# Kernel tuning notes

Hardware: AMD Instinct MI355X
Metric: run time of the kernel (lower is better)

## Reference

```python
"""Hybrid bidirectional encoder trunk: 2 layers of parallel head-group token mixing.

Each layer: adaLN-modulated RMSNorm -> ONE combined input projection whose columns are
partitioned among four mixers (Fourier / 2-D neighbourhood attention / bidirectional
retention / Conformer convolution), each with its own SiLU gate path -> concatenation
over head groups -> ONE output projection -> adaLN gate -> residual add. Final RMSNorm.

Inputs:  x (BATCH, SEQ, D_MODEL) float32, c (BATCH, D_MODEL) float32, plus per-layer
         parameters stacked along a leading DEPTH axis.
Output:  (BATCH, SEQ, D_MODEL)
"""
import jax, jax.numpy as jnp
from jax import lax

D_MODEL = 2048
BATCH = 2
SEQ = 4096
DEPTH = 2

GRID_W = 64
D_MIX = D_MODEL
N_MIXERS = 4
D_GROUP = D_MIX // N_MIXERS
HEAD_DIM = 64
N_NA_HEADS = D_GROUP // HEAD_DIM
N_RET_HEADS = D_GROUP // HEAD_DIM
N_FFT_GROUPS = 4
FFT_GROUP_DIM = D_GROUP // N_FFT_GROUPS
NA_KH_MAX = 8
NA_KW = 16
RET_CHUNK = 128
CONV_WIDTH = 31
ROPE_BASE = 10000.0
EPS = 1e-6
N_IN_PIECES = 13
D_IN = N_IN_PIECES * D_GROUP


def _rmsnorm(x, g):
    xf = x.astype(jnp.float32)
    ms = jnp.mean(xf * xf, axis=-1, keepdims=True)
    return (xf * lax.rsqrt(ms + EPS)).astype(x.dtype) * g


def _fourier_mix(u, w_fft):
    """FNet mixing: Re(2-D DFT over (positions, channels of each 128-wide group)), then linear map."""
    B, S, _ = u.shape
    uf = u.astype(jnp.float32).reshape(B, S, N_FFT_GROUPS, FFT_GROUP_DIM)
    y = jnp.real(jnp.fft.fft2(uf, axes=(1, 3), norm="ortho"))
    return y.reshape(B, S, D_GROUP).astype(u.dtype) @ w_fft


def _neighbourhood_attention(q, k, v, rel_bias):
    """2-D neighbourhood attention over the (ROWS, GRID_W) grid.
    q, k, v: (B, S, D_GROUP); rel_bias: (H, 2*NA_KH_MAX-1, 2*NA_KW-1).
    Key/value rows are gathered per query grid row; the column window is a band."""
    B, S, _ = q.shape
    rows = S // GRID_W
    kh = min(NA_KH_MAX, rows)

    def grid(t):
        return t.reshape(B, rows, GRID_W, N_NA_HEADS, HEAD_DIM)

    qg = grid(q) * (HEAD_DIM ** -0.5)
    kg, vg = grid(k), grid(v)
    r = jnp.arange(rows)
    row_start = jnp.clip(r - kh // 2, 0, rows - kh)
    key_rows = row_start[:, None] + jnp.arange(kh)[None, :]
    kb = kg[:, key_rows]
    vb = vg[:, key_rows]
    col = jnp.arange(GRID_W)
    col_start = jnp.clip(col - NA_KW // 2, 0, GRID_W - NA_KW)
    rel_c = col[None, :] - col_start[:, None]
    col_in = (rel_c >= 0) & (rel_c < NA_KW)
    dc = col[None, :] - col[:, None]
    dr = key_rows - r[:, None]
    bias = rel_bias[:, (dr + NA_KH_MAX - 1)[:, :, None, None],
                    jnp.clip(dc + NA_KW - 1, 0, 2 * NA_KW - 2)[None, None]]
    bias = bias.transpose(0, 1, 3, 2, 4)
    s = jnp.einsum('brqhd,brakhd->bhrqak', qg, kb).astype(jnp.float32)
    s = s + bias[None].astype(jnp.float32)
    s = jnp.where(col_in[:, None, :], s, -jnp.inf)
    p = jax.nn.softmax(s.reshape(B, N_NA_HEADS, rows, GRID_W, kh * GRID_W), axis=-1)
    p = p.reshape(B, N_NA_HEADS, rows, GRID_W, kh, GRID_W).astype(v.dtype)
    o = jnp.einsum('bhrqak,brakhd->brqhd', p, vb)
    return o.reshape(B, S, D_GROUP)


def _rotary(t):
    """Rotary relative-position rotation for retention q/k. t: (B, H, S, Dh) float32."""
    S = t.shape[2]
    half = HEAD_DIM // 2
    inv = ROPE_BASE ** (-jnp.arange(half, dtype=jnp.float32) / half)
    ang = jnp.arange(S, dtype=jnp.float32)[:, None] * inv[None, :]
    cos, sin = jnp.cos(ang), jnp.sin(ang)
    t1, t2 = t[..., :half], t[..., half:]
    return jnp.concatenate([t1 * cos - t2 * sin, t1 * sin + t2 * cos], axis=-1)


def _retention_direction(q, k, v, log_gamma, include_diag):
    """Chunkwise-recurrent retention in one direction. q,k,v: (B,H,S,Dh) f32; log_gamma: (H,)."""
    B, H, S, Dh = q.shape
    C = RET_CHUNK
    n = S // C
    qc = q.reshape(B, H, n, C, Dh)
    kc = k.reshape(B, H, n, C, Dh)
    vc = v.reshape(B, H, n, C, Dh)
    idx = jnp.arange(C, dtype=jnp.float32)
    diff = idx[:, None] - idx[None, :]
    mask = (diff >= 0) if include_diag else (diff > 0)
    lg = log_gamma[:, None, None]
    d_intra = jnp.where(mask, jnp.exp(lg * jnp.where(mask, diff, 0.0)), 0.0)
    scores = jnp.einsum('bhnid,bhnjd->bhnij', qc, kc) * d_intra[None, :, None]
    o_intra = jnp.einsum('bhnij,bhnjd->bhnid', scores, vc)
    k_decay = jnp.exp(log_gamma[:, None] * (C - 1 - idx)[None, :])
    kv = jnp.einsum('bhnjd,bhnje->nbhde', kc * k_decay[None, :, None, :, None], vc)
    chunk_decay = jnp.exp(log_gamma * C)[None, :, None, None]

    def step(state, kv_n):
        return chunk_decay * state + kv_n, state

    _, prev = lax.scan(step, jnp.zeros((B, H, Dh, Dh), jnp.float32), kv)
    q_decay = jnp.exp(log_gamma[:, None] * (idx + 1.0)[None, :])
    o_cross = jnp.einsum('bhnid,nbhde->bhnie', qc * q_decay[None, :, None, :, None], prev)
    return (o_intra + o_cross).reshape(B, H, S, Dh)


def _retention(q, k, v, logit_fwd, logit_bwd):
    """Bidirectional multi-scale retention: forward scan (incl. diagonal) + backward scan
    (strictly later positions) with separate decays, then per-head RMSNorm."""
    B, S, _ = q.shape

    def heads(t):
        return t.astype(jnp.float32).reshape(B, S, N_RET_HEADS, HEAD_DIM).transpose(0, 2, 1, 3)

    qh = _rotary(heads(q)) * (HEAD_DIM ** -0.5)
    kh = _rotary(heads(k))
    vh = heads(v)
    lf = jax.nn.log_sigmoid(logit_fwd.astype(jnp.float32))
    lb = jax.nn.log_sigmoid(logit_bwd.astype(jnp.float32))
    fwd = _retention_direction(qh, kh, vh, lf, True)
    bwd = _retention_direction(qh[:, :, ::-1], kh[:, :, ::-1], vh[:, :, ::-1], lb, False)[:, :, ::-1]
    o = fwd + bwd
    o = o * lax.rsqrt(jnp.mean(o * o, axis=-1, keepdims=True) + EPS)
    return o.transpose(0, 2, 1, 3).reshape(B, S, D_GROUP).astype(q.dtype)


def _conformer_conv(a, b, conv_w, conv_b, ln_g, ln_b, w_pw):
    """GLU -> centred depthwise conv (width 31) -> LayerNorm over channels -> swish -> pointwise."""
    u = a * jax.nn.sigmoid(b)
    y = lax.conv_general_dilated(
        u, conv_w[:, None, :].astype(u.dtype), window_strides=(1,),
        padding=[(CONV_WIDTH // 2, CONV_WIDTH // 2)],
        dimension_numbers=('NWC', 'WIO', 'NWC'), feature_group_count=D_GROUP) + conv_b
    yf = y.astype(jnp.float32)
    mu = jnp.mean(yf, axis=-1, keepdims=True)
    var = jnp.mean((yf - mu) ** 2, axis=-1, keepdims=True)
    y = ((yf - mu) * lax.rsqrt(var + EPS)).astype(u.dtype) * ln_g + ln_b
    return jax.nn.silu(y) @ w_pw


def setup_inputs(seed: int = 0) -> dict:
    key = jax.random.key(seed)
    ks = jax.random.split(key, 17)
    f32 = jnp.float32
    nrm = lambda k, shape, s: jax.random.normal(k, shape, f32) * s
    gam = 1.0 - 2.0 ** (-5.0 - jnp.arange(N_RET_HEADS, dtype=f32))
    ret_logit0 = jnp.log(gam) - jnp.log1p(-gam)
    return {
        "x": nrm(ks[0], (BATCH, SEQ, D_MODEL), 1.0),
        "c": nrm(ks[1], (BATCH, D_MODEL), 1.0),
        "norm_g": 1.0 + nrm(ks[2], (DEPTH, D_MODEL), 0.01),
        "w_ada": nrm(ks[3], (DEPTH, D_MODEL, 3 * D_MODEL), 0.5 * D_MODEL ** -0.5),
        "b_ada": nrm(ks[4], (DEPTH, 3 * D_MODEL), 0.01),
        "w_in": nrm(ks[5], (DEPTH, D_MODEL, D_IN), D_MODEL ** -0.5),
        "w_fft": nrm(ks[6], (DEPTH, D_GROUP, D_GROUP), D_GROUP ** -0.5),
        "na_rel_bias": nrm(ks[7], (DEPTH, N_NA_HEADS, 2 * NA_KH_MAX - 1, 2 * NA_KW - 1), 0.02),
        "ret_logit_fwd": ret_logit0[None] + nrm(ks[8], (DEPTH, N_RET_HEADS), 0.01),
        "ret_logit_bwd": ret_logit0[None] + nrm(ks[9], (DEPTH, N_RET_HEADS), 0.01),
        "conv_w": nrm(ks[10], (DEPTH, CONV_WIDTH, D_GROUP), CONV_WIDTH ** -0.5),
        "conv_b": nrm(ks[11], (DEPTH, D_GROUP), 0.01),
        "conv_ln_g": 1.0 + nrm(ks[12], (DEPTH, D_GROUP), 0.01),
        "conv_ln_b": nrm(ks[13], (DEPTH, D_GROUP), 0.01),
        "conv_w_pw": nrm(ks[14], (DEPTH, D_GROUP, D_GROUP), D_GROUP ** -0.5),
        "w_out": nrm(ks[15], (DEPTH, D_MIX, D_MODEL), D_MIX ** -0.5),
        "final_g": 1.0 + nrm(ks[16], (D_MODEL,), 0.01),
    }


def reference(x, c, norm_g, w_ada, b_ada, w_in, w_fft, na_rel_bias, ret_logit_fwd, ret_logit_bwd,
              conv_w, conv_b, conv_ln_g, conv_ln_b, conv_w_pw, w_out, final_g):
    c_act = jax.nn.silu(c)
    for l in range(DEPTH):
        mod = c_act @ w_ada[l] + b_ada[l]
        shift, scale, gate = jnp.split(mod, 3, axis=-1)
        h = _rmsnorm(x, norm_g[l]) * (1.0 + scale[:, None, :]) + shift[:, None, :]
        z = h @ w_in[l]
        (f_x, f_g, na_q, na_k, na_v, na_g, r_q, r_k, r_v, r_g,
         cv_a, cv_b, cv_g) = jnp.split(z, N_IN_PIECES, axis=-1)
        o_fft = _fourier_mix(f_x, w_fft[l]) * jax.nn.silu(f_g)
        o_na = _neighbourhood_attention(na_q, na_k, na_v, na_rel_bias[l]) * jax.nn.silu(na_g)
        o_ret = _retention(r_q, r_k, r_v, ret_logit_fwd[l], ret_logit_bwd[l]) * jax.nn.silu(r_g)
        o_cv = _conformer_conv(cv_a, cv_b, conv_w[l], conv_b[l], conv_ln_g[l], conv_ln_b[l],
                               conv_w_pw[l]) * jax.nn.silu(cv_g)
        y = jnp.concatenate([o_fft, o_na, o_ret, o_cv], axis=-1) @ w_out[l]
        x = x + gate[:, None, :] * y
    return _rmsnorm(x, final_g)
```

## Files before the change

### kernel.hip

```cpp
#include <hip/hip_runtime.h>
#include <hip/hip_cooperative_groups.h>
#include <cstdio>
#include <cstdint>
namespace cg = cooperative_groups;

#ifndef ONE_LAUNCH
#define ONE_LAUNCH 1
#endif

__device__ __forceinline__ int obid() { int b = (int)blockIdx.x; asm volatile("" : "+s"(b)); return b; }
__device__ __forceinline__ int otid() { int t; asm volatile("v_mov_b32 %0, %1" : "=v"(t) : "v"(threadIdx.x)); return t; }
namespace pg8 {
#define PG8_LAS __attribute__((address_space(3)))
typedef unsigned short bf16_t;
typedef short bf16x8 __attribute__((ext_vector_type(8)));
typedef float f32x4 __attribute__((ext_vector_type(4)));
typedef unsigned u32x4 __attribute__((ext_vector_type(4)));
constexpr int BM = 256, BK = 64, HALF = 128, HTB = HALF * BK * 2, STAGE_BYTES = 8 * HTB, NXCD = 8, WGM = 8;

__host__ __device__ __forceinline__ int lds_byte(int r, int c) { const int st = (r >> 4) * 2 + (c >> 5), rr = r & 15, cc = c & 31, ob = rr * 64 + cc * 2; return st * 1024 + (ob ^ (((ob >> 9) & 1) << 5)); }
__host__ __device__ __forceinline__ void stage_rc(int b, int& R, int& C) { const int st = b / 1024, sb = b % 1024, swz = sb ^ (((sb >> 9) & 1) << 5); R = (st >> 1) * 16 + swz / 64; C = (st & 1) * 32 + (swz % 64) / 2; }
__host__ __device__ __forceinline__ int perm32(int rho) { const int n = rho >> 4, i = rho & 15; return 8 * (i >> 2) + 4 * n + (i & 3); }

struct Unit { int pm, pn, aux, pad; const char* A; const char* B; };
// ... 24 lines not shown
    const size_t hA = (size_t)HALF * g.lda * 2, hB = (size_t)HALF * g.ldb * 2;
    const unsigned ldsw = (unsigned)wid * 1024u;
    const int aoff = lds_byte(wr * 64 + fr, fq * 8), boff = lds_byte(wc * 32 + fr, fq * 8);
#define PG8_SA(b, h) (((b) * 2 + (h)) * HTB)
#define PG8_SB(b, h) ((4 + (b) * 2 + (h)) * HTB)
#define PG8_STAGE(bufoff, gbase, voff) do { _Pragma("unroll") for (int _i = 0; _i < 2; ++_i) \
        __builtin_amdgcn_global_load_lds((const unsigned*)((const char*)(gbase) + (voff)[_i]), (PG8_LAS unsigned*)(lds + (bufoff) + ldsw + _i * 8192), 16, 0, 0); } while (0)
#define PG8_LDA(dst, b, h) do { _Pragma("unroll") for (int m = 0; m < 4; ++m) _Pragma("unroll") for (int k = 0; k < 2; ++k) dst[m][k] = *(const PG8_LAS bf16x8*)(lds + PG8_SA(b, h) + aoff + m * 2048 + k * 1024); } while (0)
#define PG8_LDB(dst, b, h) do { _Pragma("unroll") for (int n = 0; n < 2; ++n) _Pragma("unroll") for (int k = 0; k < 2; ++k) dst[n][k] = *(const PG8_LAS bf16x8*)(lds + PG8_SB(b, h) + boff + n * 2048 + k * 1024); } while (0)
#define PG8_MMA(ai, bj, At, Bt) do { __builtin_amdgcn_s_setprio(1); _Pragma("unroll") for (int m = 0; m < 4; ++m) _Pragma("unroll") for (int n = 0; n < 2; ++n) _Pragma("unroll") for (int k = 0; k < 2; ++k) \
        acc[ai][bj][m][n] = __builtin_amdgcn_mfma_f32_16x16x32_bf16(Bt[n][k], At[m][k], acc[ai][bj][m][n], 0, 0, 0); __builtin_amdgcn_s_setprio(0); } while (0)
#define PG8_WAIT_V(n) asm volatile("s_waitcnt vmcnt(" #n ")" ::: "memory")
#define PG8_WAIT_L(n) asm volatile("s_waitcnt lgkmcnt(" #n ")" ::: "memory")
#define PG8_BAR __builtin_amdgcn_s_barrier()
#define PG8_SCHED __builtin_amdgcn_sched_barrier(0)
    Unit cur, nxt; int ui = 0;
    if (!S.next(0, cur)) return;
    f32x4 acc[2][2][4][2];
#pragma unroll
    for (int a = 0; a < 2; ++a)
#pragma unroll
        for (int b = 0; b < 2; ++b)
#pragma unroll
            for (int m = 0; m < 4; ++m)
#pragma unroll
                for (int n = 0; n < 2; ++n) acc[a][b][m][n] = (f32x4){0.f, 0.f, 0.f, 0.f};
    bf16x8 At[4][2], B0[2][2], B1[2][2];
    const char* cA = cur.A; const char* cB = cur.B;
    PG8_STAGE(PG8_SB(0, 0), cB, voffB); PG8_STAGE(PG8_SB(0, 1), cB + hB, voffB); PG8_STAGE(PG8_SA(0, 0), cA, voffA); PG8_STAGE(PG8_SA(0, 1), cA + hA, voffA);
    if (wr == 1) PG8_BAR;
    PG8_WAIT_V(2); PG8_BAR;
    PG8_STAGE(PG8_SB(1, 0), cB + kstep, voffB); PG8_STAGE(PG8_SA(1, 0), cA + kstep, voffA); PG8_STAGE(PG8_SB(1, 1), cB + hB + kstep, voffB);
    PG8_WAIT_V(6); PG8_BAR;
    for (;;) {
        const bool has_next = S.next(ui + 1, nxt);
        const char* nA = has_next ? nxt.A : cA; const char* nB = has_next ? nxt.B : cB;
        for (int t = 0; t < nt; t += 2) {
            const bool last = (t == nt - 2);
            const char* a1 = cA + (size_t)(t + 1) * kstep;
            const char* a2 = last ? nA : cA + (size_t)(t + 2) * kstep; const char* b2 = last ? nB : cB + (size_t)(t + 2) * kstep;
            const char* a3 = a2 + kstep; const char* b3 = b2 + kstep;
            PG8_LDB(B0, 0, 0); PG8_LDB(B1, 0, 1); PG8_SCHED; PG8_LDA(At, 0, 0); PG8_STAGE(PG8_SA(1, 1), a1 + hA, voffA);
            PG8_WAIT_V(8); PG8_WAIT_L(0); PG8_BAR; PG8_MMA(0, 0, At, B0); PG8_MMA(0, 1, At, B1); PG8_BAR; PG8_SCHED;
            PG8_LDA(At, 0, 1); PG8_STAGE(PG8_SB(0, 0), b2, voffB); PG8_STAGE(PG8_SB(0, 1), b2 + hB, voffB); PG8_STAGE(PG8_SA(0, 0), a2, voffA);
            PG8_WAIT_V(8); PG8_WAIT_L(0); PG8_BAR; PG8_MMA(1, 0, At, B0); PG8_MMA(1, 1, At, B1); PG8_BAR; PG8_SCHED;
            PG8_LDB(B0, 1, 0); PG8_LDB(B1, 1, 1); PG8_SCHED; PG8_LDA(At, 1, 0); PG8_STAGE(PG8_SA(0, 1), a2 + hA, voffA);
            PG8_WAIT_V(8); PG8_WAIT_L(0); PG8_BAR; PG8_MMA(0, 0, At, B0); PG8_MMA(0, 1, At, B1); PG8_BAR; PG8_SCHED;
            PG8_LDA(At, 1, 1); PG8_STAGE(PG8_SB(1, 0), b3, voffB); PG8_STAGE(PG8_SB(1, 1), b3 + hB, voffB); PG8_STAGE(PG8_SA(1, 0), a3, voffA);
            PG8_WAIT_V(8); PG8_WAIT_L(0); PG8_BAR; PG8_MMA(1, 0, At, B0); PG8_MMA(1, 1, At, B1); PG8_BAR; PG8_SCHED;
        }
        if constexpr (ALIGN_EPI) { if (wr == 0) PG8_BAR; }
        E(acc, cur, wr, wc, fr, fq);
        if (!has_next) break;
#pragma unroll
        for (int a = 0; a < 2; ++a)
#pragma unroll
            for (int b = 0; b < 2; ++b)
#pragma unroll
                for (int m = 0; m < 4; ++m)
#pragma unroll
                    for (int n = 0; n < 2; ++n) acc[a][b][m][n] = (f32x4){0.f, 0.f, 0.f, 0.f};
        cur = nxt; cA = nA; cB = nB; ++ui;
        if constexpr (ALIGN_EPI) { if (wr == 1) PG8_BAR; }
    }
    PG8_WAIT_V(0);
    if constexpr (!ALIGN_EPI) { if (wr == 0) PG8_BAR; }
    PG8_BAR;
#undef PG8_SA
#undef PG8_SB
#undef PG8_STAGE
#undef PG8_LDA
#undef PG8_LDB
#undef PG8_MMA
#undef PG8_WAIT_V
#undef PG8_WAIT_L
#undef PG8_BAR
#undef PG8_SCHED
}
}

typedef unsigned short bf16;
typedef float f32x4 __attribute__((ext_vector_type(4)));
typedef unsigned u32x4 __attribute__((ext_vector_type(4)));
typedef unsigned u32x2 __attribute__((ext_vector_type(2)));
constexpr int NB = 2, SEQ = 4096, DM = 2048, MTOK = NB * SEQ, DIN = 6656, DG = 512, NL = 2;
constexpr int LDS_BYTES = 147456;
constexpr int NTHR = 512;

constexpr int WROWS = 7680;
constexpr size_t WS_WIN = 0;
constexpr size_t WS_WOUT = WS_WIN + (size_t)NL * WROWS * DM * 2;
constexpr size_t WS_WCS = WS_WOUT + (size_t)NL * DM * DM * 2;
constexpr size_t WS_WFXB = WS_WCS + (size_t)NL * 1024 * DG * 2;
constexpr size_t WS_WPW = WS_WFXB + (size_t)NL * DM * DG * 2;
constexpr size_t WS_DC = WS_WPW + (size_t)NL * DG * DG * 2;
constexpr size_t WS_DS = WS_DC + (size_t)2304 * 2048 * 2;
constexpr size_t WS_PQF = WS_DS + (size_t)2048 * 2048 * 2;
constexpr size_t WS_ROPE = WS_PQF + (size_t)NB * DG * 2 * 2048 * 2;
constexpr size_t WS_MOD = WS_ROPE + (size_t)SEQ * 32 * 8;
constexpr size_t WS_U = WS_MOD + 131072;
constexpr size_t WS_PART = WS_U + (size_t)MTOK * DM * 2;
constexpr size_t WS_Z = WS_U + (size_t)4 * MTOK * DG * 4;
constexpr size_t WS_PQT = WS_Z + (size_t)MTOK * DIN * 2;
constexpr size_t WS_CVH = WS_PQT + (size_t)NB * DG * 2 * SEQ * 2;
constexpr size_t WS_CAT = WS_CVH + (size_t)MTOK * DG * 2;
constexpr size_t WS_KV = WS_CAT + (size_t)MTOK * DM * 2;
constexpr size_t WS_BAR = WS_KV + (size_t)2 * NB * 8 * 32 * 4096 * 4;
constexpr size_t WS_END = WS_BAR + 16384;

struct Params {
    const float* x; const float* c; const float* norm_g; const float* w_ada; const float* b_ada; const float* w_in; const float* w_fft; const float* na_bias;
    const float* rl_f; const float* rl_b; const float* conv_w; const float* conv_b; const float* ln_g; const float* ln_b; const float* w_pw; const float* w_out; const float* final_g;
    float* out; unsigned char* ws; int ph_lo, ph_hi;
};

#if defined(__HIP_DEVICE_COMPILE__)
typedef const __attribute__((address_space(4))) Params* KParams;
__device__ __forceinline__ KParams kparams() { KParams k = (KParams)__builtin_amdgcn_kernarg_segment_ptr(); asm volatile("" : "+s"(k)); return k; }
#else
typedef const Params* KParams;
__device__ __forceinline__ KParams kparams() { return nullptr; }
#endif
__device__ __forceinline__ unsigned f2bf(float f) { unsigned u = __float_as_uint(f); return (u + 0x7fffu + ((u >> 16) & 1u)) >> 16; }
__device__ __forceinline__ unsigned pk2(float lo, float hi) { return f2bf(lo) | (f2bf(hi) << 16); }
__device__ __forceinline__ float bf2f(bf16 b) { return __uint_as_float((unsigned)b << 16); }
__device__ __forceinline__ float bflo(unsigned u) { return __uint_as_float(u << 16); }
__device__ __forceinline__ float bfhi(unsigned u) { return __uint_as_float(u & 0xffff0000u); }
__device__ __forceinline__ float silu_f(float v) { return v / (1.f + __expf(-v)); }
__device__ __forceinline__ float wave_sum(float v) {
#pragma unroll
    for (int o = 1; o < 64; o <<= 1) v += __shfl_xor(v, o);
    return v;
}
__device__ __forceinline__ float wave_max(float v) {
#pragma unroll
    for (int o = 1; o < 64; o <<= 1) v = fmaxf(v, __shfl_xor(v, o));
    return v;
}

struct SchedS {
    pg8::StaticOrder o; const char* A; const char* B; size_t ta, tb;
    __device__ __forceinline__ bool next(int i, pg8::Unit& u) const { if (!o.next(i, u)) return false; u.A = A + (size_t)u.pm * ta; u.B = B + (size_t)u.pn * tb; u.aux = 0; return true; }
};
__device__ __forceinline__ SchedS make_sched(const void* A, int lda, const void* B, int ldb, int M, int N, int shift = 0) {
    SchedS s; s.o.init(M, N, (int)gridDim.x, (int)((obid() + gridDim.x - shift) % gridDim.x)); s.A = (const char*)A; s.B = (const char*)B; s.ta = (size_t)256 * lda * 2; s.tb = (size_t)256 * ldb * 2; return s;
}
struct SchedZ {
    pg8::StaticOrder o; const char* A; const char* B; int late;
    __device__ __forceinline__ bool next(int i, pg8::Unit& u) const { if (!o.next(i, u)) return false; const int jn = u.pn;
        u.pn = late ? (jn < 2 ? 2 + jn : 22 + jn) : (jn < 20 ? jn + 4 : jn + 6);
        u.A = A + (size_t)u.pm * (256 * DM * 2); u.B = B + (size_t)u.pn * (256 * DM * 2); u.aux = 0; return true; }
};
struct SchedDFT {
    const char* DC; const char* DSn; const char* PQF; int G, c;
    __device__ __forceinline__ bool next(int i, pg8::Unit& u) const {
        if (c < 0) return false;
        const int L = __builtin_amdgcn_readfirstlane(i * G + c); if (L >= 68) return false;
        const int b = L / 34, t = L % 34, odd = (t >= 18) ? 1 : 0, tt = odd ? t - 18 : t; u.pm = tt >> 1; u.pn = tt & 1; u.aux = b * 2 + odd;
        u.A = (odd ? DSn : DC) + (size_t)u.pm * (256 * 2048 * 2);
        u.B = PQF + ((size_t)(b * 512 + u.pn * 256) * 4096 + odd * 2048) * 2; return true;
    }
};

struct EpiZ {
    static constexpr bool PERM = true;
    bf16* O; int ldc;
    __device__ __forceinline__ void operator()(const pg8::f32x4 (&acc)[2][2][4][2], const pg8::Unit& u, int wr, int wc, int fr, int fq) const {
        const int row0 = u.pm * 256 + wr * 64 + fr, col0 = u.pn * 256 + wc * 32 + 8 * fq;
#pragma unroll
        for (int ai = 0; ai < 2; ++ai)
#pragma unroll
            for (int m = 0; m < 4; ++m) { bf16* rowp = O + (size_t)(row0 + ai * 128 + m * 16) * ldc + col0;
#pragma unroll
                for (int bj = 0; bj < 2; ++bj) { const pg8::f32x4 v0 = acc[ai][bj][m][0], v1 = acc[ai][bj][m][1]; u32x4 w;
                    w.x = pg8::cvt_pk_bf16(v0[0], v0[1]); w.y = pg8::cvt_pk_bf16(v0[2], v0[3]); w.z = pg8::cvt_pk_bf16(v1[0], v1[1]); w.w = pg8::cvt_pk_bf16(v1[2], v1[3]);
                    *(u32x4*)(rowp + bj * 128) = w; } }
    }
};
struct EpiZ2 {
    static constexpr bool PERM = true;
    bf16* O; bf16* PQ;
    __device__ __forceinline__ void operator()(const pg8::f32x4 (&acc)[2][2][4][2], const pg8::Unit& u, int wr, int wc, int fr, int fq) const {
        const int row0 = u.pm * 256 + wr * 64 + fr;
        if (u.pn < 26) { const int col0 = u.pn * 256 + wc * 32 + 8 * fq;
#pragma unroll
            for (int ai = 0; ai < 2; ++ai)
#pragma unroll
                for (int m = 0; m < 4; ++m) { bf16* rowp = O + (size_t)(row0 + ai * 128 + m * 16) * DIN + col0;
#pragma unroll
                    for (int bj = 0; bj < 2; ++bj) { const pg8::f32x4 v0 = acc[ai][bj][m][0], v1 = acc[ai][bj][m][1]; u32x4 w;
                        w.x = pg8::cvt_pk_bf16(v0[0], v0[1]); w.y = pg8::cvt_pk_bf16(v0[2], v0[3]); w.z = pg8::cvt_pk_bf16(v1[0], v1[1]); w.w = pg8::cvt_pk_bf16(v1[2], v1[3]);
                        *(u32x4*)(rowp + bj * 128) = w; } }
        } else { const int np0 = (u.pn - 26) * 256 + wc * 32 + 8 * fq;
#pragma unroll
            for (int bj = 0; bj < 2; ++bj) { const int np = np0 + bj * 128, pq = np >> 9, n = np & 511;
#pragma unroll
                for (int ai = 0; ai < 2; ++ai)
#pragma unroll
                    for (int m = 0; m < 4; ++m) { const int row = row0 + ai * 128 + m * 16, b = row >> 12, sq = row & 4095;
                        bf16* dst = PQ + ((size_t)(b * 512 + n) * 2 + pq) * 4096 + sq;
#pragma unroll
                        for (int nn = 0; nn < 2; ++nn)
#pragma unroll
                            for (int j = 0; j < 4; ++j) dst[(size_t)(4 * nn + j) * 8192] = (bf16)f2bf(acc[ai][bj][m][nn][j]); } }
        }
    }
};
struct EpiGate {
    static constexpr bool PERM = true;
    bf16* O; const bf16* Z; int coff, goff;
    __device__ __forceinline__ void operator()(const pg8::f32x4 (&acc)[2][2][4][2], const pg8::Unit& u, int wr, int wc, int fr, int fq) const {
        const int row0 = u.pm * 256 + wr * 64 + fr, col0 = u.pn * 256 + wc * 32 + 8 * fq;
#pragma unroll
        for (int ai = 0; ai < 2; ++ai)
#pragma unroll
            for (int m = 0; m < 4; ++m) { const size_t row = (size_t)(row0 + ai * 128 + m * 16);
#pragma unroll
                for (int bj = 0; bj < 2; ++bj) { const pg8::f32x4 v0 = acc[ai][bj][m][0], v1 = acc[ai][bj][m][1];
                    const u32x4 gz = *(const u32x4*)(Z + row * DIN + goff + col0 + bj * 128); u32x4 w;
                    w.x = pg8::cvt_pk_bf16(v0[0] * silu_f(bflo(gz.x)), v0[1] * silu_f(bfhi(gz.x))); w.y = pg8::cvt_pk_bf16(v0[2] * silu_f(bflo(gz.y)), v0[3] * silu_f(bfhi(gz.y)));
                    w.z = pg8::cvt_pk_bf16(v1[0] * silu_f(bflo(gz.z)), v1[1] * silu_f(bfhi(gz.z))); w.w = pg8::cvt_pk_bf16(v1[2] * silu_f(bflo(gz.w)), v1[3] * silu_f(bfhi(gz.w)));
                    *(u32x4*)(O + row * DM + coff + col0 + bj * 128) = w; } }
    }
};
struct EpiPart {
    static constexpr bool PERM = false;
    float* P;
    __device__ __forceinline__ void operator()(const pg8::f32x4 (&acc)[2][2][4][2], const pg8::Unit& u, int wr, int wc, int fr, int fq) const {
        const int row0 = u.pm * 256 + wr * 64 + fr, col0 = u.pn * 256 + wc * 32 + 4 * fq;
        float* base = (u.aux & 1) ? P + (size_t)2 * 2304 * 512 + (size_t)(u.aux >> 1) * 2048 * 512 : P + (size_t)(u.aux >> 1) * 2304 * 512;
#pragma unroll
        for (int ai = 0; ai < 2; ++ai)
#pragma unroll
            for (int m = 0; m < 4; ++m) { float* rowp = base + (size_t)(row0 + ai * 128 + m * 16) * 512 + col0;
#pragma unroll
                for (int bj = 0; bj < 2; ++bj)
#pragma unroll
                    for (int n = 0; n < 2; ++n) *(pg8::f32x4*)(rowp + bj * 128 + n * 16) = acc[ai][bj][m][n]; }
    }
};
struct EpiRes {
    static constexpr bool PERM = false;
    const float* xin; float* xout; const float* gate;
    __device__ __forceinline__ void operator()(const pg8::f32x4 (&acc)[2][2][4][2], const pg8::Unit& u, int wr, int wc, int fr, int fq) const {
        const int row0 = u.pm * 256 + wr * 64 + fr, col0 = u.pn * 256 + wc * 32 + 4 * fq;
        const float* gp = gate + (size_t)(u.pm >> 4) * 6144 + col0;
        pg8::f32x4 gv[2][2];
#pragma unroll
        for (int bj = 0; bj < 2; ++bj)
#pragma unroll
            for (int n = 0; n < 2; ++n) gv[bj][n] = *(const pg8::f32x4*)(gp + bj * 128 + n * 16);
#pragma unroll
        for (int ai = 0; ai < 2; ++ai)
#pragma unroll
            for (int m = 0; m < 4; ++m) { const size_t ro = (size_t)(row0 + ai * 128 + m * 16) * DM + col0;
#pragma unroll
                for (int bj = 0; bj < 2; ++bj)
#pragma unroll
                    for (int n = 0; n < 2; ++n) { const pg8::f32x4 xi = *(const pg8::f32x4*)(xin + ro + bj * 128 + n * 16);
                        *(pg8::f32x4*)(xout + ro + bj * 128 + n * 16) = xi + gv[bj][n] * acc[ai][bj][m][n]; } }
    }
};

struct TPItem { const float* src; bf16* dst; int N, K; };
__device__ __forceinline__ TPItem tp_decode(const Params& p, int it, int tid) {
    constexpr int T_IN = 32 * 96, T_OUT = 32 * 32, T_S = 64, T_L = T_IN + T_OUT + T_S;
    const int l = it / T_L; int r = it % T_L; const float* W; bf16* WT; int K, N, kb, nb;
    if (r < T_IN) { W = p.w_in + (size_t)l * DM * DIN; WT = (bf16*)(p.ws + WS_WIN) + (size_t)l * WROWS * DM; K = DM; N = DIN; kb = r / 96; nb = 8 + r % 96; }
    else if (r < T_IN + T_OUT) { r -= T_IN; W = p.w_out + (size_t)l * DM * DM; WT = (bf16*)(p.ws + WS_WOUT) + (size_t)l * DM * DM; K = DM; N = DM; kb = r >> 5; nb = r & 31; }
    else { r -= T_IN + T_OUT; W = p.w_pw + (size_t)l * DG * DG; WT = (bf16*)(p.ws + WS_WPW) + (size_t)l * DG * DG; K = DG; N = DG; kb = r >> 3; nb = r & 7; }
    TPItem t; t.N = N; t.K = K;
    t.src = W + (size_t)(kb * 64 + (tid >> 4)) * N + nb * 64 + (tid & 15) * 4;
    t.dst = WT + (size_t)(nb * 64 + (tid >> 3)) * K + kb * 64 + (tid & 7) * 8;
    return t;
}
__device__ __forceinline__ void tp_store(const TPItem& t, int tid, const f32x4& v0, const f32x4& v1, float* scr) {
    { const int kk = tid >> 4, nn = (tid & 15) * 4;
      scr[kk * 65 + nn] = v0[0]; scr[kk * 65 + nn + 1] = v0[1]; scr[kk * 65 + nn + 2] = v0[2]; scr[kk * 65 + nn + 3] = v0[3];
      scr[(kk + 32) * 65 + nn] = v1[0]; scr[(kk + 32) * 65 + nn + 1] = v1[1]; scr[(kk + 32) * 65 + nn + 2] = v1[2]; scr[(kk + 32) * 65 + nn + 3] = v1[3]; }
    __syncthreads();
    { const int n = tid >> 3, kc = (tid & 7) * 8; const float* s = scr + kc * 65 + n; u32x4 o;
      o.x = pk2(s[0], s[65]); o.y = pk2(s[2 * 65], s[3 * 65]); o.z = pk2(s[4 * 65], s[5 * 65]); o.w = pk2(s[6 * 65], s[7 * 65]);
      *(u32x4*)t.dst = o; }
    __syncthreads();
}

__device__ __forceinline__ void ph_prologue(const Params& p_, unsigned char* lds) {
    const Params p = *kparams(); (void)p_;
    const int tid = otid(), lane = tid & 63, wave = tid >> 6, G = gridDim.x, bid = obid();
    float* scr = (float*)lds;
    { constexpr int T_TOT = NL * (32 * 96 + 32 * 32 + 64);
      int it = bid; TPItem cur; f32x4 a0, a1;
      if (it < T_TOT) { cur = tp_decode(p, it, tid); a0 = *(const f32x4*)cur.src; a1 = *(const f32x4*)(cur.src + (size_t)32 * cur.N); }
      while (it < T_TOT) { const int nit = it + G; TPItem nxt = cur; f32x4 b0 = a0, b1 = a1;
          if (nit < T_TOT) { nxt = tp_decode(p, nit, tid); b0 = *(const f32x4*)nxt.src; b1 = *(const f32x4*)(nxt.src + (size_t)32 * nxt.N); }
          tp_store(cur, tid, a0, a1, scr);
          cur = nxt; a0 = b0; a1 = b1; it = nit; } }
    { bf16* Wfx = (bf16*)(p.ws + WS_WFXB);
      for (int e = bid * NTHR + tid; e < NL * DM * DG / 8; e += G * NTHR) { const int l = e >> 17, r = e & 131071, k = r >> 6, c8 = (r & 63) * 8;
          const float* src = p.w_in + ((size_t)l * DM + k) * DIN + c8; const f32x4 a = *(const f32x4*)src, b4 = *(const f32x4*)(src + 4);
          u32x4 o; o.x = pk2(a[0], a[1]); o.y = pk2(a[2], a[3]); o.z = pk2(b4[0], b4[1]); o.w = pk2(b4[2], b4[3]);
          *(u32x4*)(Wfx + ((size_t)l * DM + k) * DG + c8) = o; } }
    { float* Wl = (float*)lds; float* tr = Wl + 128 * 65; bf16* Wcs = (bf16*)(p.ws + WS_WCS);
      for (int t2 = G - 1 - bid; t2 < 256; t2 += G) {
          const int t = t2 >> 1, ch = t2 & 1, l = t >> 6, pq = (t >> 5) & 1, g = (t >> 3) & 3, n0 = (t & 7) * 64;
#pragma unroll
          for (int i = 0; i < 4; ++i) { const int m = (tid >> 4) + 32 * i, nn = (tid & 15) * 4;
              const f32x4 v = *(const f32x4*)(p.w_fft + ((size_t)l * DG + g * 128 + m) * DG + n0 + nn);
              Wl[m * 65 + nn] = v[0]; Wl[m * 65 + nn + 1] = v[1]; Wl[m * 65 + nn + 2] = v[2]; Wl[m * 65 + nn + 3] = v[3]; }
          if (tid < 128) tr[tid] = pq ? sinpif((float)tid * (1.f / 64.f)) : cospif((float)tid * (1.f / 64.f));
          __syncthreads();
          const int nn = tid >> 3, cc = ch * 64 + (tid & 7) * 8; float acc[8];
// ... 296 lines not shown
    __syncthreads();
}

__device__ __forceinline__ void na2_task(const Params& p_, int l, int task, unsigned char* lds) {
    const Params p = *kparams(); (void)p_;
    const int tid = otid(), lane = tid & 63, w = tid >> 6, fr = lane & 15, fq = lane >> 4;
    const int hp = task & 3, rq = (task >> 2) & 63, b = task >> 8;
    const int row_start = min(max(rq - 4, 0), 56);
    const bf16* Z = (const bf16*)(p.ws + WS_Z); bf16* CAT = (bf16*)(p.ws + WS_CAT);
    bf16* VT = (bf16*)lds; float* BI = (float*)(lds + 133120);
    const int hh = w >> 2, h = hp * 2 + hh, qb = w & 3, kst = min(max(16 * qb - 8, 0), 32);
    const int c = 16 * qb + fr; const size_t qtok = (size_t)b * SEQ + rq * 64 + c;
    bf16x8v qf[2], kfr[8][2];
#pragma unroll
    for (int ks = 0; ks < 2; ++ks) qf[ks] = *(const bf16x8v*)(Z + qtok * DIN + 2 * DG + h * 64 + 32 * ks + 8 * fq);
#pragma unroll
    for (int i = 0; i < 8; ++i) { const int a = i / 2, ci = i % 2;
        const size_t ktok = (size_t)b * SEQ + (row_start + a) * 64 + kst + 16 * ci + fr;
#pragma unroll
        for (int ks = 0; ks < 2; ++ks) kfr[i][ks] = *(const bf16x8v*)(Z + ktok * DIN + 3 * DG + h * 64 + 32 * ks + 8 * fq); }
    asm volatile("" ::: "memory");
    for (int i = tid; i < 930; i += NTHR) BI[i] = p.na_bias[(size_t)(l * 8 + hp * 2) * 465 + i];
    { const int pair = lane & 31, chunk = (lane >> 5) + 2 * (w & 3);
      unsigned* VTd = (unsigned*)(VT + (size_t)hh * 64 * 520);
      u32x4 xs[8], ys[8];
#pragma unroll
      for (int a = 0; a < 8; ++a) { const size_t tok = (size_t)b * SEQ + (row_start + a) * 64 + 2 * pair;
          const bf16* src = Z + tok * DIN + 4 * DG + h * 64 + chunk * 8; xs[a] = *(const u32x4*)src; ys[a] = *(const u32x4*)(src + DIN); }
      asm volatile("" ::: "memory");
#pragma unroll
      for (int a = 0; a < 8; ++a) { const unsigned xu[4] = {xs[a].x, xs[a].y, xs[a].z, xs[a].w}, yu[4] = {ys[a].x, ys[a].y, ys[a].z, ys[a].w};
#pragma unroll
          for (int i = 0; i < 4; ++i) { VTd[(chunk * 8 + 2 * i) * 260 + a * 32 + pair] = (xu[i] & 0xffffu) | (yu[i] << 16);
              VTd[(chunk * 8 + 2 * i + 1) * 260 + a * 32 + pair] = (xu[i] >> 16) | (yu[i] & 0xffff0000u); } } }
    __syncthreads();
    const int col_start = min(max(c - 8, 0), 48);
    const float* bi = BI + hh * 465;
    float sc[16][4]; float mx = -1e30f;
#pragma unroll
    for (int hf = 0; hf < 2; ++hf) {
        if (hf == 1) {
#pragma unroll
            for (int i = 0; i < 8; ++i) { const int a = 4 + i / 2, ci = i % 2;
                const size_t ktok = (size_t)b * SEQ + (row_start + a) * 64 + kst + 16 * ci + fr;
#pragma unroll
                for (int ks = 0; ks < 2; ++ks) kfr[i][ks] = *(const bf16x8v*)(Z + ktok * DIN + 3 * DG + h * 64 + 32 * ks + 8 * fq); }
            asm volatile("" ::: "memory");
        }
#pragma unroll
        for (int i = 0; i < 8; ++i) { const int a = 4 * hf + i / 2, ci = i % 2, kt = a * 2 + ci;
            f32x4 acc = {0.f, 0.f, 0.f, 0.f};
#pragma unroll
            for (int ks = 0; ks < 2; ++ks) acc = MFMA16(kfr[i][ks], qf[ks], acc);
            const int dr = row_start + a - rq;
#pragma unroll
            for (int r = 0; r < 4; ++r) { const int kc = kst + 16 * ci + 4 * fq + r, rel = kc - col_start, dc = kc - c;
                float v = acc[r] * 0.125f + bi[(dr + 7) * 31 + min(max(dc + 15, 0), 30)];
                v = (rel >= 0 && rel < 16) ? v : -1e30f; sc[kt][r] = v; mx = fmaxf(mx, v); } }
    }
    mx = fmaxf(mx, __shfl_xor(mx, 16)); mx = fmaxf(mx, __shfl_xor(mx, 32));
    float sum = 0.f; unsigned pp[16][2];
#pragma unroll
    for (int kt = 0; kt < 16; ++kt) { const float e0 = __expf(sc[kt][0] - mx), e1 = __expf(sc[kt][1] - mx), e2 = __expf(sc[kt][2] - mx), e3 = __expf(sc[kt][3] - mx);
        sum += (e0 + e1) + (e2 + e3); pp[kt][0] = pk2(e0, e1); pp[kt][1] = pk2(e2, e3); }
    sum += __shfl_xor(sum, 16); sum += __shfl_xor(sum, 32);
    const float inv = 1.f / sum;
    const bf16* VTh = VT + (size_t)hh * 64 * 520;
#pragma unroll
    for (int dt = 0; dt < 4; ++dt) { f32x4 o = {0.f, 0.f, 0.f, 0.f};
#pragma unroll
        for (int t = 0; t < 8; ++t) { const int k0 = 2 * t, k1 = 2 * t + 1, a0 = k0 / 2, c0 = k0 % 2, a1 = k1 / 2, c1 = k1 % 2;
            const u32x2 vlo = *(const u32x2*)(VTh + (16 * dt + fr) * 520 + a0 * 64 + kst + 16 * c0 + 4 * fq), vhi = *(const u32x2*)(VTh + (16 * dt + fr) * 520 + a1 * 64 + kst + 16 * c1 + 4 * fq);
            o = MFMA16(mk8(vlo.x, vlo.y, vhi.x, vhi.y), mk8(pp[k0][0], pp[k0][1], pp[k1][0], pp[k1][1]), o); }
        const u32x2 gz = *(const u32x2*)(Z + qtok * DIN + 5 * DG + h * 64 + 16 * dt + 4 * fq); u32x2 ov;
        ov.x = pk2(o[0] * inv * silu_f(bflo(gz.x)), o[1] * inv * silu_f(bfhi(gz.x))); ov.y = pk2(o[2] * inv * silu_f(bflo(gz.y)), o[3] * inv * silu_f(bfhi(gz.y)));
        *(u32x2*)(CAT + qtok * DM + 512 + h * 64 + 16 * dt + 4 * fq) = ov; }
    __syncthreads();
}

__device__ __forceinline__ void conv_task(const Params& p_, int l, int task, unsigned char* lds) {
    const Params p = *kparams(); (void)p_;
    const int tid = otid(), lane = tid & 63, wave = tid >> 6;
    float* us = (float*)lds; float* ys = us + 46 * 512;
    const bf16* Z = (const bf16*)(p.ws + WS_Z);
    const int b = task >> 8, t0 = (task & 255) * 16;
    { u32x4 av[6], gv[6];
#pragma unroll
      for (int it = 0; it < 6; ++it) { const int idx = tid + it * NTHR, tt = idx >> 6, cc = (idx & 63) * 8, tok = t0 - 15 + tt;
          av[it] = (u32x4){0u, 0u, 0u, 0u}; gv[it] = av[it];
          if (idx < 46 * 64 && tok >= 0 && tok < SEQ) { const bf16* zr = Z + (size_t)(b * SEQ + tok) * DIN; av[it] = *(const u32x4*)(zr + 10 * DG + cc); gv[it] = *(const u32x4*)(zr + 11 * DG + cc); } }
      asm volatile("" ::: "memory");
#pragma unroll
      for (int it = 0; it < 6; ++it) { const int idx = tid + it * NTHR, tt = idx >> 6, cc = (idx & 63) * 8;
          if (idx < 46 * 64) { const u32x4 a = av[it], g = gv[it]; f32x4 u0, u1;
              u0[0] = bflo(a.x) / (1.f + __expf(-bflo(g.x))); u0[1] = bfhi(a.x) / (1.f + __expf(-bfhi(g.x))); u0[2] = bflo(a.y) / (1.f + __expf(-bflo(g.y))); u0[3] = bfhi(a.y) / (1.f + __expf(-bfhi(g.y)));
              u1[0] = bflo(a.z) / (1.f + __expf(-bflo(g.z))); u1[1] = bfhi(a.z) / (1.f + __expf(-bfhi(g.z))); u1[2] = bflo(a.w) / (1.f + __expf(-bflo(g.w))); u1[3] = bfhi(a.w) / (1.f + __expf(-bfhi(g.w)));
              *(f32x4*)(us + tt * 512 + cc) = u0; *(f32x4*)(us + tt * 512 + cc + 4) = u1; } } }
    float w[31];
#pragma unroll
    for (int k = 0; k < 31; ++k) w[k] = p.conv_w[(size_t)(l * 31 + k) * DG + tid];
    const float cb = p.conv_b[l * DG + tid];
    __syncthreads();
    for (int t = 0; t < 16; ++t) { float acc = cb;
#pragma unroll
        for (int k = 0; k < 31; ++k) acc += w[k] * us[(t + k) * 512 + tid];
        ys[t * 512 + tid] = acc; }
    __syncthreads();
#pragma unroll
    for (int tw = 0; tw < 2; ++tw) { const int t = wave + 8 * tw; float v[8]; float s = 0.f;
#pragma unroll
        for (int j = 0; j < 8; ++j) { v[j] = ys[t * 512 + lane + 64 * j]; s += v[j]; }
        const float mu = wave_sum(s) * (1.f / 512.f); float q = 0.f;
#pragma unroll
        for (int j = 0; j < 8; ++j) { v[j] -= mu; q += v[j] * v[j]; }
        const float rstd = rsqrtf(wave_sum(q) * (1.f / 512.f) + 1e-6f);
        bf16* orow = (bf16*)(p.ws + WS_CVH) + (size_t)(b * SEQ + t0 + t) * DG;
#pragma unroll
        for (int j = 0; j < 8; ++j) { const int ch = lane + 64 * j; const float y = v[j] * rstd * p.ln_g[l * DG + ch] + p.ln_b[l * DG + ch]; orow[ch] = (bf16)f2bf(silu_f(y)); } }
    __syncthreads();
}

__device__ __forceinline__ void ph_mixA(const Params& p, int l, unsigned char* lds) {
    const int G = gridDim.x, bid = obid();
    for (int t = bid; t < 512 * REP_R1; t += G) ret1_task(p, l, t & 511, lds);
    if (G == 256 && REP_NA == 1) {
        if (bid < 128) na2_task(p, l, bid, lds);
        else for (int i = 0; i < 3; ++i) na2_task(p, l, 128 + (bid - 128) * 3 + i, lds);
    } else for (int t = bid; t < 512 * REP_NA; t += G) na2_task(p, l, t & 511, lds);
    if (G == 256 && REP_CV == 1) {
        if (bid < 128) conv_task(p, l, bid, lds);
        else for (int i = 0; i < 3; ++i) conv_task(p, l, 128 + (bid - 128) * 3 + i, lds);
    } else for (int t = bid; t < 512 * REP_CV; t += G) conv_task(p, l, t & 511, lds);
}

__device__ __forceinline__ void ph_fold(const Params& p_) {
    const Params p = *kparams(); (void)p_;
    const bf16* PQ = (const bf16*)(p.ws + WS_PQT); bf16* PQF = (bf16*)(p.ws + WS_PQF);
    for (int e = obid() * NTHR + otid(); e < NB * DG * 2 * 256; e += gridDim.x * NTHR) {
        const int row = e >> 8, s0 = (e & 255) * 8, pq = row & 1;
        const bf16* src = PQ + (size_t)row * 4096;
        const u32x4 own = *(const u32x4*)(src + s0), low = *(const u32x4*)(src + 4096 - s0 - 8);
        const float top = (s0 == 0) ? 0.f : bf2f(src[4096 - s0]);
        const float sg = pq ? -1.f : 1.f;
        float o[8];
        o[0] = bflo(own.x) + sg * top;            o[1] = bfhi(own.x) + sg * bfhi(low.w);
        o[2] = bflo(own.y) + sg * bflo(low.w);    o[3] = bfhi(own.y) + sg * bfhi(low.z);
        o[4] = bflo(own.z) + sg * bflo(low.z);    o[5] = bfhi(own.z) + sg * bfhi(low.y);
        o[6] = bflo(own.w) + sg * bflo(low.y);    o[7] = bfhi(own.w) + sg * bfhi(low.x);
        if (s0 == 0 && pq) o[0] = 0.f;
        u32x4 w; w.x = pk2(o[0], o[1]); w.y = pk2(o[2], o[3]); w.z = pk2(o[4], o[5]); w.w = pk2(o[6], o[7]);
        *(u32x4*)(PQF + (size_t)row * 2048 + s0) = w;
    }
}
__device__ __forceinline__ void ph_combine(const Params& p_) {
    const Params p = *kparams(); (void)p_;
    const float* Ce = (const float*)(p.ws + WS_PART); const float* So = Ce + (size_t)2 * 2304 * 512;
    bf16* CAT = (bf16*)(p.ws + WS_CAT); const bf16* Z = (const bf16*)(p.ws + WS_Z); const bf16* PQ = (const bf16*)(p.ws + WS_PQT);
    for (int e = obid() * NTHR + otid(); e < MTOK * DG / 4; e += gridDim.x * NTHR) {
        const int row = e >> 7, c4 = (e & 127) * 4, b = row >> 12, k = row & 4095, kk = (k <= 2048) ? k : 4096 - k;
        f32x4 s = *(const f32x4*)(Ce + ((size_t)b * 2304 + kk) * 512 + c4);
        if (kk != 0 && kk != 2048) { const f32x4 so = *(const f32x4*)(So + ((size_t)b * 2048 + kk) * 512 + c4); s = (k <= 2048) ? s - so : s + so; }
        const float alt = (k & 1) ? -1.f : 1.f;
#pragma unroll
        for (int j = 0; j < 4; ++j) s[j] += alt * bf2f(PQ[((size_t)(b * 512 + c4 + j) * 2) * 4096 + 2048]);
        const u32x2 gz = *(const u32x2*)(Z + (size_t)row * DIN + DG + c4);
        u32x2 w; w.x = pk2(s[0] * silu_f(bflo(gz.x)), s[1] * silu_f(bfhi(gz.x))); w.y = pk2(s[2] * silu_f(bflo(gz.y)), s[3] * silu_f(bfhi(gz.y)));
        *(u32x2*)(CAT + (size_t)row * DM + c4) = w;
    }
}

#define XB_TMO      128
#define XB_XCNT(j)  (256  + 64 * (j))
#define XB_XSUB(j)  (1280 + 64 * (j))
#define XB_XGEN(j)  (2304 + 64 * (j))
#define XB_TOP      3328
#define XB_TOPGEN   3392
#define XCD_BAR_WORDS 3456
#define XB_SPIN_CAP (1u << 20)
__device__ __forceinline__ unsigned xb_ld(unsigned* p)              { return __hip_atomic_load(p, __ATOMIC_RELAXED, __HIP_MEMORY_SCOPE_AGENT); }
__device__ __forceinline__ unsigned xb_add(unsigned* p, unsigned v) { return __hip_atomic_fetch_add(p, v, __ATOMIC_RELAXED, __HIP_MEMORY_SCOPE_AGENT); }
__device__ __forceinline__ unsigned xb_xcc_id() { return (unsigned)__builtin_amdgcn_s_getreg((3 << 11) | 20) & 0xFu; }
#define XB_SPIN(cond, bar) do { unsigned _sp = 0; while (cond) { __builtin_amdgcn_s_sleep(1); \
    if ((++_sp & 255u) == 0u) { if (xb_ld(&(bar)[XB_TMO])) break; if (_sp > XB_SPIN_CAP) { atomicAdd(&(bar)[XB_TMO], 1u); break; } } } } while (0)
struct XcdBarrier { unsigned* bar; unsigned x; volatile PG8_LAS unsigned* st; };
__device__ __forceinline__ XcdBarrier xcd_barrier_post(unsigned* bar, volatile PG8_LAS unsigned* st) {
    XcdBarrier b; b.bar = bar; b.x = xb_xcc_id(); b.st = st;
    if (otid() == 0) (void)xb_add(&bar[XB_XCNT(b.x)], 1u);
    return b;
}
__device__ __forceinline__ void xcd_barrier_complete(unsigned* bar, unsigned x, unsigned& nloc, unsigned& nx) {
    const unsigned G = gridDim.x * gridDim.y * gridDim.z;
    unsigned sum, cnt, mine, sp = 0u;
    for (;;) {
        sum = 0u; cnt = 0u; mine = 0u;
#pragma unroll
        for (unsigned j = 0; j < 16; ++j) { const unsigned c = xb_ld(&bar[XB_XCNT(j)]); sum += c; cnt += (c > 0u) ? 1u : 0u; mine = (j == x) ? c : mine; }
        if (sum == G) break;
        __builtin_amdgcn_s_sleep(1);
        if ((++sp & 255u) == 0u) { if (xb_ld(&bar[XB_TMO])) break; if (sp > XB_SPIN_CAP) { atomicAdd(&bar[XB_TMO], 1u); break; } }
    }
    nloc = mine > 0u ? mine : 1u; nx = cnt > 0u ? cnt : 1u;
}
__device__ __forceinline__ void xcd_barrier(const XcdBarrier& b) {
    asm volatile("s_waitcnt vmcnt(0)" ::: "memory");
    __syncthreads();
    if (otid() == 0) {
        unsigned* bar = b.bar;
        __builtin_amdgcn_s_waitcnt(0);
        unsigned nloc = b.st[0], nx = b.st[1];
        if (nloc == 0u) { xcd_barrier_complete(bar, b.x, nloc, nx); b.st[0] = nloc; b.st[1] = nx; }
        const unsigned old = xb_add(&bar[XB_XSUB(b.x)], 1u);
        const unsigned gen = old / nloc;
        if (old + 1u == (gen + 1u) * nloc) {
            __builtin_amdgcn_fence(__ATOMIC_RELEASE, "agent");
            asm volatile("s_waitcnt vmcnt(0)" ::: "memory");
            const unsigned og = xb_add(&bar[XB_TOP], 1u);
            const unsigned tg = og / nx;
            if (og + 1u == (tg + 1u) * nx) xb_add(&bar[XB_TOPGEN], 1u);
            else XB_SPIN(xb_ld(&bar[XB_TOPGEN]) == tg, bar);
            __builtin_amdgcn_fence(__ATOMIC_ACQUIRE, "agent");
            xb_add(&bar[XB_XGEN(b.x)], 1u);
            asm volatile("s_waitcnt vmcnt(0)" ::: "memory");
        } else {
            XB_SPIN(xb_ld(&bar[XB_XGEN(b.x)]) == gen, bar);
            __builtin_amdgcn_fence(__ATOMIC_ACQUIRE, "agent");
            asm volatile("s_waitcnt vmcnt(0)" ::: "memory");
        }
    }
    __syncthreads();
}

constexpr int NPH = 14;
__global__ void __launch_bounds__(NTHR) mega(Params p) {
    extern __shared__ __attribute__((aligned(16))) unsigned char lds[];
    cg::grid_group grid = cg::this_grid();
    PG8_LAS unsigned char* ldsl = (PG8_LAS unsigned char*)lds;
    const int lo = p.ph_lo, hi = p.ph_hi;
#define IN(k) (lo <= (k) && (k) < hi)
#define SEAM(k) do { if (IN(k) && IN((k) + 1)) { xcd_barrier(xb); } } while (0)
    bf16* Zb = (bf16*)(kparams()->ws + WS_Z); bf16* CAT = (bf16*)(kparams()->ws + WS_CAT);
    volatile PG8_LAS unsigned* xst = (volatile PG8_LAS unsigned*)(ldsl + LDS_BYTES - 16);
    { const int t0_ = otid(); if (t0_ < 4) xst[t0_] = 0u; }
    __syncthreads();
    XcdBarrier xb = xcd_barrier_post((unsigned*)(kparams()->ws + WS_BAR), xst);
    if (p.ph_lo < 0) grid.sync();
    if (IN(0)) REPEAT(REP_PRO) { ph_prologue(p, lds); __syncthreads(); }
    SEAM(0);
    if (IN(0) && IN(1)) for (int r_ = 1; r_ < REP_SUB; ++r_) xcd_barrier(xb);
#pragma unroll
    for (int l = 0; l < NL; ++l) {
        const int pb = 1 + 6 * l;
        const char* Wl = (const char*)(kparams()->ws + WS_WIN + (size_t)l * WROWS * DM * 2);
        if (IN(pb)) {
            if (l == 0) {
#pragma unroll
                for (int ll = 0; ll < NL; ++ll) {
                    SchedS S = make_sched(kparams()->ws + WS_WCS + (size_t)ll * 1024 * DG * 2, DG, kparams()->ws + WS_WFXB + (size_t)ll * DM * DG * 2, DG, 1024, DM, 32 * ll);
                    EpiZ E{(bf16*)(kparams()->ws + WS_WIN + ((size_t)ll * WROWS + 6656) * DM * 2), DM};
                    pg8::gemm_phase<EpiZ, SchedS, true>(ldsl, pg8::Gemm{DG, DG, DG}, S, E);
                }
            }
            REPEAT(REP_NORM) ph_norm(p, l);
        }
        SEAM(pb);
        if (IN(pb + 1)) REPEAT(REP_Z) {
            SchedZ S; S.o.init(MTOK, 24 * 256, (int)gridDim.x, obid()); S.A = (const char*)(kparams()->ws + WS_U); S.B = Wl; S.late = 0;
            EpiZ2 E{Zb, (bf16*)(kparams()->ws + WS_PQT)};
            pg8::gemm_phase<EpiZ2, SchedZ, true>(ldsl, pg8::Gemm{DM, DM, DM}, S, E);
        }
        SEAM(pb + 1);
        if (IN(pb + 2)) {
            {
                SchedZ S; S.o.init(MTOK, 4 * 256, (int)gridDim.x, obid()); S.A = (const char*)(kparams()->ws + WS_U); S.B = Wl; S.late = 1;
                EpiZ2 E{Zb, (bf16*)(kparams()->ws + WS_PQT)};
                pg8::gemm_phase<EpiZ2, SchedZ, true>(ldsl, pg8::Gemm{DM, DM, DM}, S, E);
            }
            REPEAT(REP_MIX) ph_mixA(p, l, lds);
            ph_fold(p);
        }
        SEAM(pb + 2);
        if (IN(pb + 3)) REPEAT(REP_P3) {
            const int G_ = (int)gridDim.x, b_ = obid(); const bool bal = (G_ == 256);
            {
                SchedDFT S{(const char*)(kparams()->ws + WS_DC), (const char*)(kparams()->ws + WS_DS), (const char*)(kparams()->ws + WS_PQF), G_, b_};
                EpiPart E{(float*)(kparams()->ws + WS_PART)};
                pg8::gemm_phase<EpiPart, SchedDFT, true>(ldsl, pg8::Gemm{2048, 4096, 2048}, S, E); }
            {
                SchedS S = make_sched(kparams()->ws + WS_CVH, DG, kparams()->ws + WS_WPW + (size_t)l * DG * DG * 2, DG, MTOK, DG, 68);
                EpiGate E{CAT, Zb, 1536, 12 * DG};
                pg8::gemm_phase<EpiGate, SchedS, true>(ldsl, pg8::Gemm{DG, DG, DG}, S, E); }
            if (bal && REP_R2 == 1) { for (int t = b_ - 68; t >= 0 && t < 512; t += 188) ret2_task(p, l, t, lds); }
            else for (int t = b_; t < 512 * REP_R2; t += G_) ret2_task(p, l, t & 511, lds);
        }
        SEAM(pb + 3);
        if (IN(pb + 4)) REPEAT(REP_CMB) ph_combine(p);
        SEAM(pb + 4);
        if (IN(pb + 5)) REPEAT(l == 0 ? REP_OUT : 1) {
            SchedS S = make_sched(CAT, DM, kparams()->ws + WS_WOUT + (size_t)l * DM * DM * 2, DM, MTOK, DM);
            EpiRes E{(l == 0) ? kparams()->x : kparams()->out, kparams()->out, (const float*)(kparams()->ws + WS_MOD) + (size_t)l * 2 * 6144 + 4096};
            pg8::gemm_phase<EpiRes, SchedS, true>(ldsl, pg8::Gemm{DM, DM, DM}, S, E);
        }
        SEAM(pb + 5);
    }
    if (IN(NPH - 1)) ph_final(p);
#undef IN
#undef SEAM
}

extern "C" void kernel_launch(void* const* d_in, const int* in_sizes, int n_in, void* d_out, int out_size, void* d_ws, size_t ws_size, hipStream_t stream) {
    static int grid_blocks = 0;
    if (grid_blocks == 0) {
        if (n_in != 17 || ws_size < WS_END) { fprintf(stderr, "kernel_launch: n_in %d ws %zu (need %zu)\n", n_in, ws_size, (size_t)WS_END); grid_blocks = -1; return; }
        int dev = 0, cus = 0, per_cu = 0;
        hipGetDevice(&dev); hipDeviceGetAttribute(&cus, hipDeviceAttributeMultiprocessorCount, dev);
        if (hipFuncSetAttribute((const void*)mega, hipFuncAttributeMaxDynamicSharedMemorySize, LDS_BYTES) != hipSuccess) { fprintf(stderr, "hipFuncSetAttribute failed\n"); grid_blocks = -1; return; }
        if (hipOccupancyMaxActiveBlocksPerMultiprocessor(&per_cu, (const void*)mega, NTHR, LDS_BYTES) != hipSuccess || per_cu < 1) { fprintf(stderr, "occupancy query: %d\n", per_cu); per_cu = 1; }
        (void)hipGetLastError();
        grid_blocks = cus * 1;
    }
    if (grid_blocks < 0) return;
    Params p{};
    p.x = (const float*)d_in[0]; p.c = (const float*)d_in[1]; p.norm_g = (const float*)d_in[2]; p.w_ada = (const float*)d_in[3]; p.b_ada = (const float*)d_in[4];
    p.w_in = (const float*)d_in[5]; p.w_fft = (const float*)d_in[6]; p.na_bias = (const float*)d_in[7]; p.rl_f = (const float*)d_in[8]; p.rl_b = (const float*)d_in[9];
    p.conv_w = (const float*)d_in[10]; p.conv_b = (const float*)d_in[11]; p.ln_g = (const float*)d_in[12]; p.ln_b = (const float*)d_in[13]; p.w_pw = (const float*)d_in[14];
    p.w_out = (const float*)d_in[15]; p.final_g = (const float*)d_in[16];
    p.out = (float*)d_out; p.ws = (unsigned char*)d_ws;
#if ONE_LAUNCH
    if (hipMemsetAsync((char*)d_ws + WS_BAR, 0, 16384, stream) != hipSuccess) { fprintf(stderr, "memset of the barrier words failed\n"); return; }
    p.ph_lo = 0; p.ph_hi = NPH;
    void* args[] = {&p};
    hipError_t e = hipLaunchCooperativeKernel((const void*)mega, dim3(grid_blocks), dim3(NTHR), args, LDS_BYTES, stream);
    if (e != hipSuccess) fprintf(stderr, "cooperative launch failed: %s (grid %d)\n", hipGetErrorString(e), grid_blocks);
#else
    for (int ph = 0; ph < NPH; ++ph) { p.ph_lo = ph; p.ph_hi = ph + 1; hipLaunchKernelGGL(mega, dim3(grid_blocks), dim3(NTHR), LDS_BYTES, stream, p); }
#endif
}
```

Baseline: 1.129 ms.

## Drop Nyquist DFT tiles, compute them via alternating-sum pass and rebalance phase

Reduces the DFT GEMM work units from 68 to 64 by dropping the extra tile that covered the Nyquist row (k=2048). That row is now computed by a separate wave-level alternating-sum reduction over the folded input, and the combine phase reads it from a new workspace slot. The phase-3 block assignment is also rebalanced: the conv pointwise GEMM now shifts by 192 and retention tasks are split into fixed chunks of 3 or 2 per block. The cost is an extra small reduction pass and a more intricate schedule that assumes exactly 256 blocks.

```diff
diff --git a/kernel.hip b/kernel.hip
--- a/kernel.hip
+++ b/kernel.hip
@@ -200,12 +200,12 @@
         u.A = A + (size_t)u.pm * (256 * DM * 2); u.B = B + (size_t)u.pn * (256 * DM * 2); u.aux = 0; return true; }
 };
 struct SchedDFT {
-    const char* DC; const char* DSn; const char* PQF; int G, c;
+    const char* DC; const char* PQF; int G, c;
     __device__ __forceinline__ bool next(int i, pg8::Unit& u) const {
         if (c < 0) return false;
-        const int L = __builtin_amdgcn_readfirstlane(i * G + c); if (L >= 68) return false;
-        const int b = L / 34, t = L % 34, odd = (t >= 18) ? 1 : 0, tt = odd ? t - 18 : t; u.pm = tt >> 1; u.pn = tt & 1; u.aux = b * 2 + odd;
-        u.A = (odd ? DSn : DC) + (size_t)u.pm * (256 * 2048 * 2);
+        const int L = __builtin_amdgcn_readfirstlane(i * G + c); if (L >= 64) return false;
+        const int b = L >> 5, t = L & 31, odd = t >> 4, tt = t & 15; u.pm = tt >> 1; u.pn = tt & 1; u.aux = b * 2 + odd;
+        u.A = DC + (size_t)odd * (WS_DS - WS_DC) + (size_t)u.pm * (256 * 2048 * 2);
         u.B = PQF + ((size_t)(b * 512 + u.pn * 256) * 4096 + odd * 2048) * 2; return true;
     }
 };
@@ -808,13 +808,26 @@
         *(u32x4*)(PQF + (size_t)row * 2048 + s0) = w;
     }
 }
+__device__ __forceinline__ void ph_alt(const Params& p_) {
+    const Params p = *kparams(); (void)p_;
+    const int tid = otid(), lane = tid & 63, wave = tid >> 6; const bf16* PQF = (const bf16*)(p.ws + WS_PQF);
+    float* dst = (float*)(p.ws + WS_PART) + (size_t)(2 * 2304 + 2 * 2048) * 512;
+    for (int r = obid() * 8 + wave; r < NB * DG; r += gridDim.x * 8) {
+        const u32x4* src = (const u32x4*)(PQF + (size_t)r * 4096) + lane; float acc = 0.f;
+#pragma unroll
+        for (int j = 0; j < 4; ++j) { const u32x4 v = src[64 * j];
+            acc += (bflo(v.x) - bfhi(v.x)) + (bflo(v.y) - bfhi(v.y)) + (bflo(v.z) - bfhi(v.z)) + (bflo(v.w) - bfhi(v.w)); }
+        acc = wave_sum(acc);
+        if (lane == 0) dst[r] = acc;
+    }
+}
 __device__ __forceinline__ void ph_combine(const Params& p_) {
     const Params p = *kparams(); (void)p_;
     const float* Ce = (const float*)(p.ws + WS_PART); const float* So = Ce + (size_t)2 * 2304 * 512;
     bf16* CAT = (bf16*)(p.ws + WS_CAT); const bf16* Z = (const bf16*)(p.ws + WS_Z); const bf16* PQ = (const bf16*)(p.ws + WS_PQT);
     for (int e = obid() * NTHR + otid(); e < MTOK * DG / 4; e += gridDim.x * NTHR) {
         const int row = e >> 7, c4 = (e & 127) * 4, b = row >> 12, k = row & 4095, kk = (k <= 2048) ? k : 4096 - k;
-        f32x4 s = *(const f32x4*)(Ce + ((size_t)b * 2304 + kk) * 512 + c4);
+        f32x4 s = (kk == 2048) ? *(const f32x4*)(Ce + (size_t)(2 * 2304 + 2 * 2048) * 512 + b * 512 + c4) : *(const f32x4*)(Ce + ((size_t)b * 2304 + kk) * 512 + c4);
         if (kk != 0 && kk != 2048) { const f32x4 so = *(const f32x4*)(So + ((size_t)b * 2048 + kk) * 512 + c4); s = (k <= 2048) ? s - so : s + so; }
         const float alt = (k & 1) ? -1.f : 1.f;
 #pragma unroll
@@ -938,15 +951,20 @@
         if (IN(pb + 3)) REPEAT(REP_P3) {
             const int G_ = (int)gridDim.x, b_ = obid(); const bool bal = (G_ == 256);
             {
-                SchedDFT S{(const char*)(kparams()->ws + WS_DC), (const char*)(kparams()->ws + WS_DS), (const char*)(kparams()->ws + WS_PQF), G_, b_};
+                SchedDFT S{(const char*)(kparams()->ws + WS_DC), (const char*)(kparams()->ws + WS_PQF), G_, b_};
                 EpiPart E{(float*)(kparams()->ws + WS_PART)};
                 pg8::gemm_phase<EpiPart, SchedDFT, true>(ldsl, pg8::Gemm{2048, 4096, 2048}, S, E); }
             {
-                SchedS S = make_sched(kparams()->ws + WS_CVH, DG, kparams()->ws + WS_WPW + (size_t)l * DG * DG * 2, DG, MTOK, DG, 68);
+                SchedS S = make_sched(kparams()->ws + WS_CVH, DG, kparams()->ws + WS_WPW + (size_t)l * DG * DG * 2, DG, MTOK, DG, bal ? 192 : 0);
                 EpiGate E{CAT, Zb, 1536, 12 * DG};
                 pg8::gemm_phase<EpiGate, SchedS, true>(ldsl, pg8::Gemm{DG, DG, DG}, S, E); }
-            if (bal && REP_R2 == 1) { for (int t = b_ - 68; t >= 0 && t < 512; t += 188) ret2_task(p, l, t, lds); }
+            if (bal && REP_R2 == 1) {
+                int t0 = 0, nt_ = 0;
+                if (b_ >= 192) { t0 = 384 + (b_ - 192) * 2; nt_ = 2; } else if (b_ >= 64) { t0 = (b_ - 64) * 3; nt_ = 3; }
+                for (int i = 0; i < nt_; ++i) ret2_task(p, l, t0 + i, lds);
+            }
             else for (int t = b_; t < 512 * REP_R2; t += G_) ret2_task(p, l, t & 511, lds);
+            ph_alt(p);
         }
         SEAM(pb + 3);
         if (IN(pb + 4)) REPEAT(REP_CMB) ph_combine(p);
```

Result: no change. 1.116 ms (-1.2%).
